# Performance work log

Hardware: AMD Instinct MI355X
Metric: run time of the kernel (lower is better)

## Reference

```python
"""Hybrid streaming-encoder trunk: 4 layers of parallel head groups (multi-scale causal pooling
mixer + Griffin RG-LRU recurrent mixer) sharing one combined input projection and one output
projection, followed by a squared-ReLU MLP, with Hymba-style meta tokens.

Inputs:  x (BATCH, SEQ, D_MODEL) float32 plus learned parameters (stacked over DEPTH).
Output:  (BATCH, SEQ, D_MODEL) float32.
"""
import jax, jax.numpy as jnp
from jax import lax

D_MODEL = 1024
BATCH = 2
SEQ = 8192
DEPTH = 4

N_META = 16
D_MIX = D_MODEL
D_POOL = D_MIX // 2
D_RNN = D_MIX // 2
POOL_WINDOWS = (2, 4, 8, 16)
N_POOL_GROUPS = len(POOL_WINDOWS)
POOL_GROUP_DIM = D_POOL // N_POOL_GROUPS
N_RNN_HEADS = 8
RNN_HEAD_DIM = D_RNN // N_RNN_HEADS
CONV_WIDTH = 4
LRU_C = 8.0
D_IN_PROJ = D_POOL + D_RNN + D_RNN
D_FF = 4 * D_MODEL
EPS = 1e-6


def rms_norm(x, g):
    xf = x.astype(jnp.float32)
    y = xf * lax.rsqrt(jnp.mean(xf * xf, axis=-1, keepdims=True) + EPS)
    return (y * g.astype(jnp.float32)).astype(x.dtype)


def multiscale_pool_mixer(u, pool_w, pool_b, pool_scale):
    """u: (B, T, D_POOL). Per channel group: trailing mean over window k (cumulative-sum form,
    averaged over the frames actually present) minus the token, then a per-group linear map
    and a learned per-channel scale."""
    B, T, _ = u.shape
    uf = u.astype(jnp.float32)
    cs = jnp.concatenate([jnp.zeros((B, 1, D_POOL), jnp.float32), jnp.cumsum(uf, axis=1)], axis=1)
    upper = cs[:, 1:]
    t_idx = jnp.arange(T, dtype=jnp.float32)[None, :, None]
    pooled = []
    for g, k in enumerate(POOL_WINDOWS):
        sl = slice(g * POOL_GROUP_DIM, (g + 1) * POOL_GROUP_DIM)
        cs_g = cs[:, :, sl]
        lower = jnp.pad(cs_g[:, :T + 1 - k], ((0, 0), (k - 1, 0), (0, 0)))
        count = jnp.minimum(t_idx + 1.0, float(k))
        pooled.append((upper[:, :, sl] - lower) / count)
    pooled = jnp.concatenate(pooled, axis=-1) - uf
    pg = pooled.astype(u.dtype).reshape(B, T, N_POOL_GROUPS, POOL_GROUP_DIM)
    mapped = jnp.einsum('btgi,gij->btgj', pg, pool_w).reshape(B, T, D_POOL) + pool_b
    return mapped * pool_scale


def rglru_mixer(u, gate, conv_w, conv_b, gate_r_w, gate_r_b, gate_i_w, gate_i_b, lru_lambda):
    """Griffin recurrent branch. u, gate: (B, T, D_RNN)."""
    B, T, _ = u.shape
    upad = jnp.pad(u, ((0, 0), (CONV_WIDTH - 1, 0), (0, 0)))
    xc = conv_b + sum(upad[:, k:k + T] * conv_w[k] for k in range(CONV_WIDTH))
    xh = xc.reshape(B, T, N_RNN_HEADS, RNN_HEAD_DIM)
    r = jax.nn.sigmoid((jnp.einsum('bthi,hij->bthj', xh, gate_r_w).reshape(B, T, D_RNN) + gate_r_b).astype(jnp.float32))
    i = jax.nn.sigmoid((jnp.einsum('bthi,hij->bthj', xh, gate_i_w).reshape(B, T, D_RNN) + gate_i_b).astype(jnp.float32))
    log_a = -LRU_C * r * jax.nn.softplus(-lru_lambda.astype(jnp.float32))
    a = jnp.exp(log_a)
    mult = jnp.sqrt(-jnp.expm1(2.0 * log_a))
    b = mult * (i * xc.astype(jnp.float32))

    def combine(left, right):
        a_l, b_l = left
        a_r, b_r = right
        return a_l * a_r, a_r * b_l + b_r

    _, h = lax.associative_scan(combine, (a, b), axis=1)
    return h.astype(u.dtype) * jax.nn.gelu(gate)


def hybrid_mixer(xn, w_in, pool_w, pool_b, pool_scale, conv_w, conv_b, gate_r_w, gate_r_b,
                 gate_i_w, gate_i_b, lru_lambda, group_norm_g, w_out):
    proj = xn @ w_in
    u_pool = proj[..., :D_POOL]
    u_rnn = proj[..., D_POOL:D_POOL + D_RNN]
    u_gate = proj[..., D_POOL + D_RNN:]
    y_pool = multiscale_pool_mixer(u_pool, pool_w, pool_b, pool_scale)
    y_rnn = rglru_mixer(u_rnn, u_gate, conv_w, conv_b, gate_r_w, gate_r_b, gate_i_w, gate_i_b, lru_lambda)
    y = jnp.concatenate([rms_norm(y_pool, group_norm_g[:D_POOL]),
                         rms_norm(y_rnn, group_norm_g[D_POOL:])], axis=-1)
    return y @ w_out


def sq_relu_mlp(xn, w_up, w_down):
    h = jax.nn.relu(xn @ w_up)
    return (h * h) @ w_down


def setup_inputs(seed: int = 0) -> dict:
    key = jax.random.key(seed)
    ks = jax.random.split(key, 24)
    f32 = jnp.float32
    nrm = lambda k, shape, s: jax.random.normal(k, shape, f32) * s
    a0 = jax.random.uniform(ks[11], (DEPTH, D_RNN), f32, 0.9, 0.999)
    p = a0 ** (1.0 / LRU_C)
    lru_lambda = jnp.log(p) - jnp.log1p(-p)
    return {
        "x": nrm(ks[0], (BATCH, SEQ, D_MODEL), 1.0),
        "meta_tokens": nrm(ks[1], (N_META, D_MODEL), 1.0),
        "mix_norm_g": 1.0 + nrm(ks[2], (DEPTH, D_MODEL), 0.1),
        "w_in": nrm(ks[3], (DEPTH, D_MODEL, D_IN_PROJ), D_MODEL ** -0.5),
        "pool_w": nrm(ks[4], (DEPTH, N_POOL_GROUPS, POOL_GROUP_DIM, POOL_GROUP_DIM), POOL_GROUP_DIM ** -0.5),
        "pool_b": nrm(ks[5], (DEPTH, D_POOL), 0.02),
        "pool_scale": 0.5 + nrm(ks[6], (DEPTH, D_POOL), 0.1),
        "conv_w": nrm(ks[7], (DEPTH, CONV_WIDTH, D_RNN), CONV_WIDTH ** -0.5),
        "conv_b": nrm(ks[8], (DEPTH, D_RNN), 0.02),
        "gate_r_w": nrm(ks[9], (DEPTH, N_RNN_HEADS, RNN_HEAD_DIM, RNN_HEAD_DIM), RNN_HEAD_DIM ** -0.5),
        "gate_r_b": nrm(ks[10], (DEPTH, D_RNN), 0.02),
        "gate_i_w": nrm(ks[12], (DEPTH, N_RNN_HEADS, RNN_HEAD_DIM, RNN_HEAD_DIM), RNN_HEAD_DIM ** -0.5),
        "gate_i_b": nrm(ks[13], (DEPTH, D_RNN), 0.02),
        "lru_lambda": lru_lambda,
        "group_norm_g": 1.0 + nrm(ks[14], (DEPTH, D_MIX), 0.1),
        "w_out": nrm(ks[15], (DEPTH, D_MIX, D_MODEL), D_MIX ** -0.5),
        "mlp_norm_g": 1.0 + nrm(ks[16], (DEPTH, D_MODEL), 0.1),
        "w_up": nrm(ks[17], (DEPTH, D_MODEL, D_FF), D_MODEL ** -0.5),
        "w_down": nrm(ks[18], (DEPTH, D_FF, D_MODEL), D_FF ** -0.5),
        "final_norm_g": 1.0 + nrm(ks[19], (D_MODEL,), 0.1),
    }


def reference(x, meta_tokens, mix_norm_g, w_in, pool_w, pool_b, pool_scale, conv_w, conv_b,
              gate_r_w, gate_r_b, gate_i_w, gate_i_b, lru_lambda, group_norm_g, w_out,
              mlp_norm_g, w_up, w_down, final_norm_g):
    B = x.shape[0]
    meta = jnp.broadcast_to(meta_tokens.astype(x.dtype)[None], (B, N_META, D_MODEL))
    h = jnp.concatenate([meta, x], axis=1)
    for l in range(DEPTH):
        h = h + hybrid_mixer(rms_norm(h, mix_norm_g[l]), w_in[l], pool_w[l], pool_b[l], pool_scale[l],
                             conv_w[l], conv_b[l], gate_r_w[l], gate_r_b[l], gate_i_w[l], gate_i_b[l],
                             lru_lambda[l], group_norm_g[l], w_out[l])
        h = h + sq_relu_mlp(rms_norm(h, mlp_norm_g[l]), w_up[l], w_down[l])
    h = rms_norm(h, final_norm_g)
    return h[:, N_META:]
```

## Files before the change

kernel.hip:

```cpp
#include <hip/hip_runtime.h>
#include <hip/hip_cooperative_groups.h>
#include <cstdio>
#include <cstdint>
namespace cg = cooperative_groups;
namespace pg8 {
#define PG8_LAS __attribute__((address_space(3)))
typedef unsigned short bf16_t;
typedef short bf16x8 __attribute__((ext_vector_type(8)));
typedef float f32x4 __attribute__((ext_vector_type(4)));
typedef unsigned u32x4 __attribute__((ext_vector_type(4)));
constexpr int BM = 256, BK = 64, HALF = 128, HTB = HALF * BK * 2  , STAGE_BYTES = 8 * HTB, NXCD = 8, WGM = 8;

__host__ __device__ __forceinline__ int lds_byte(int r, int c) { const int st = (r >> 4) * 2 + (c >> 5), rr = r & 15, cc = c & 31, ob = rr * 64 + cc * 2; return st * 1024 + (ob ^ (((ob >> 9) & 1) << 5)); }
__host__ __device__ __forceinline__ void stage_rc(int b, int& R, int& C) { const int st = b / 1024, sb = b % 1024, swz = sb ^ (((sb >> 9) & 1) << 5); R = (st >> 1) * 16 + swz / 64; C = (st & 1) * 32 + (swz % 64) / 2; }
__host__ __device__ __forceinline__ int perm32(int rho) { const int n = rho >> 4, i = rho & 15; return 8 * (i >> 2) + 4 * n + (i & 3); }

struct Unit { int pm, pn; };
struct Gemm { const bf16_t* A; const bf16_t* Bt; int M, N, K, gap; };

struct StaticOrder {
    int nM, nN, nwg, G, c;
    __host__ __device__ void init(int M, int N, int G_, int c_) { nM = M / BM; nN = N / BM; nwg = nM * nN; G = G_; c = c_; }
    __host__ __device__ bool next(int i, Unit& u) const {
        const long L = (long)i * G + c; if (L >= nwg) return false;
// ... 116 lines not shown
    PG8_BAR;
    if constexpr (Epi::AFTER_DRAIN) { E.fused(acc, cur, wr, wc, fr, fq, lds, wid, lane); S.done(cur); }
#undef PG8_SA
#undef PG8_SB
#undef PG8_STAGE
#undef PG8_LDA
#undef PG8_LDB
#undef PG8_MMA
#undef PG8_WAIT_V
#undef PG8_WAIT_L
#undef PG8_BAR
#undef PG8_SCHED
}
}

#define LAS __attribute__((address_space(3)))
typedef unsigned short bf16;
typedef unsigned u32x4 __attribute__((ext_vector_type(4)));
typedef unsigned u32x2 __attribute__((ext_vector_type(2)));
typedef float f32x4 __attribute__((ext_vector_type(4)));
typedef short bf16x8 __attribute__((ext_vector_type(8)));
constexpr int D = 1024, SEQ = 8192, NB = 2, NMETA = 16, TT = SEQ + NMETA, M = NB * SEQ, DEPTH = 4, DIN = 1536, FF = 4096, DH = 512;
constexpr float EPS = 1e-6f;
constexpr size_t MiB = 1u << 20;
constexpr size_t WS_CTL = 0;
constexpr size_t WS_POOLW = 1 * MiB, WS_GR = WS_POOLW + 512 * 1024, WS_GI = WS_GR + 256 * 1024;
constexpr size_t WS_SP = 2 * MiB, WS_HMETA = WS_SP + 64 * 1024, WS_MIDMETA = WS_HMETA + 64 * 1024;
constexpr size_t WS_SS = 3 * MiB, WS_CARA = 4 * MiB, WS_CARH = WS_CARA + 512 * 1024;
constexpr size_t WS_W = 8 * MiB, W_LAYER = 21 * MiB, W_IN = 0, W_OUT = 3 * MiB, W_UP = 5 * MiB, W_DOWN = 13 * MiB;
constexpr size_t WS_HB = 92 * MiB, WS_MID = 124 * MiB;
constexpr size_t WS_PROJ = WS_MID, WS_Y = WS_MID + 48 * MiB + 256 * 1024, WS_HL = WS_Y + 32 * MiB + 256 * 1024, WS_P = WS_HL + 32 * MiB + 256 * 1024, WS_END = 256 * MiB;
static_assert(WS_PROJ + (size_t)NB * TT * DIN * 2 <= WS_Y && WS_Y + (size_t)NB * TT * D * 2 <= WS_HL && WS_HL + (size_t)NB * TT * DH * 4 <= WS_P && WS_P + (size_t)NB * TT * DH * 2 <= WS_END, "ws map");
static_assert(WS_W + DEPTH * W_LAYER <= WS_HB && WS_HB + (size_t)M * D * 2 <= WS_MID && WS_MID + (size_t)M * FF * 2 <= WS_END, "ws map 2");
constexpr int LDS_BYTES = 131072 + 16384;

struct Params {
    const float* in[20];
    float* out;
    unsigned char* ws;
};

__device__ __forceinline__ unsigned cvt_pk(float lo, float hi) { return pg8::cvt_pk_bf16(lo, hi); }
__device__ __forceinline__ float bf_lo(unsigned w) { return __builtin_bit_cast(float, w << 16); }
__device__ __forceinline__ float bf_hi(unsigned w) { return __builtin_bit_cast(float, w & 0xffff0000u); }
__device__ __forceinline__ void unpack8(const u32x4 w, float (&f)[8]) {
    f[0] = bf_lo(w.x); f[1] = bf_hi(w.x); f[2] = bf_lo(w.y); f[3] = bf_hi(w.y); f[4] = bf_lo(w.z); f[5] = bf_hi(w.z); f[6] = bf_lo(w.w); f[7] = bf_hi(w.w);
}
__device__ __forceinline__ u32x4 pack8(const float (&f)[8]) { u32x4 w; w.x = cvt_pk(f[0], f[1]); w.y = cvt_pk(f[2], f[3]); w.z = cvt_pk(f[4], f[5]); w.w = cvt_pk(f[6], f[7]); return w; }
__device__ __forceinline__ float wave_sum(float v) {
#pragma unroll
    for (int o = 1; o < 64; o <<= 1) v += __shfl_xor(v, o);
    return v;
}
template <int CTRL> __device__ __forceinline__ float dppf(float old, float src) {
    return __builtin_bit_cast(float, __builtin_amdgcn_update_dpp(__builtin_bit_cast(int, old), __builtin_bit_cast(int, src), CTRL, 0xf, 0xf, false));
}
template <int DD> __device__ __forceinline__ float shiftd(float cur, float prev) {
    const float t = dppf<0x100 + (16 - DD)>(0.f, prev);
    return dppf<0x110 + DD>(t, cur);
}
__device__ __forceinline__ float sigm(float v) { return __builtin_amdgcn_rcpf(1.0f + __expf(-v)); }
__device__ __forceinline__ int outchan(int n, int rho) { return 32 * (n >> 1) + 8 * (rho >> 2) + 4 * (n & 1) + (rho & 3); }

__device__ __forceinline__ float row_rstd(const float* ss, int r) {
    const f32x4* s4 = (const f32x4*)(ss + (size_t)r * 16);
    const f32x4 a = s4[0], b = s4[1], c = s4[2], d = s4[3];
    const float s = ((a.x + a.y) + (a.z + a.w)) + ((b.x + b.y) + (b.z + b.w)) + ((c.x + c.y) + (c.z + c.w)) + ((d.x + d.y) + (d.z + d.w));
// ... 133 lines not shown
            const bf16x8 bfr = *(const bf16x8*)(Bt + (size_t)(n0 + fr) * K + kk + 8 * fq);
            acc = __builtin_amdgcn_mfma_f32_16x16x32_bf16(bfr, af, acc, 0, 0, 0);
        }
        ssq += __shfl_xor(ssq, 16); ssq += __shfl_xor(ssq, 32);
        LAS float* rp = red + (wid * 64 + lane) * 5;
        rp[0] = acc[0]; rp[1] = acc[1]; rp[2] = acc[2]; rp[3] = acc[3]; rp[4] = ssq;
        __syncthreads();
        if (wid == 0) {
            float a0 = 0.f, a1 = 0.f, a2 = 0.f, a3 = 0.f, sq = 0.f;
#pragma unroll
            for (int w = 0; w < 8; ++w) { const LAS float* q = red + (w * 64 + lane) * 5; a0 += q[0]; a1 += q[1]; a2 += q[2]; a3 += q[3]; sq += q[4]; }
            const int col = n0 + 4 * fq;
            if (MODE == 1) { f32x4* hp = (f32x4*)(hm + fr * D + col); f32x4 h = *hp; h.x += a0; h.y += a1; h.z += a2; h.w += a3; *hp = h; }
            else {
                const float rs = 1.0f / sqrtf(sq * (1.0f / D) + EPS); a0 *= rs; a1 *= rs; a2 *= rs; a3 *= rs;
                if (MODE == 0) { u32x2 w; w.x = cvt_pk(a0, a1); w.y = cvt_pk(a2, a3); bf16* pr = (bf16*)(p.ws + WS_PROJ);
                    *(u32x2*)(pr + (size_t)fr * DIN + col) = w; *(u32x2*)(pr + (size_t)(TT + fr) * DIN + col) = w; }
                else { a0 = fmaxf(a0, 0.f); a1 = fmaxf(a1, 0.f); a2 = fmaxf(a2, 0.f); a3 = fmaxf(a3, 0.f);
                    u32x2 w; w.x = cvt_pk(a0 * a0, a1 * a1); w.y = cvt_pk(a2 * a2, a3 * a3); *(u32x2*)((bf16*)(p.ws + WS_MIDMETA) + (size_t)fr * FF + col) = w; }
            }
        }
        __syncthreads();
    }
}

__device__ __forceinline__ void m1_phase(const Params& p, LAS unsigned char* lds, int G, int l) {
    int tid_ = threadIdx.x; asm volatile("" : "+v"(tid_));
    const int tid = tid_, lane = tid & 63, wid = __builtin_amdgcn_readfirstlane(tid >> 6), fr = lane & 15, fq = lane >> 4;
    LAS float* cst = (LAS float*)lds;
    for (int i = tid; i < 8 * DH; i += 512) { const int row = i >> 9, ch = i & 511; float v;
        if (row < 4) v = p.in[7][(l * 4 + row) * DH + ch]; else if (row == 4) v = p.in[8][l * DH + ch]; else if (row == 5) v = p.in[10][l * DH + ch];
        else if (row == 6) v = p.in[12][l * DH + ch]; else v = ((const float*)(p.ws + WS_SP))[l * DH + ch];
        cst[i] = v; }
    __syncthreads();
    const bf16* proj = (const bf16*)(p.ws + WS_PROJ);
    const bf16* Wr = (const bf16*)(p.ws + WS_GR) + (size_t)(l * 8 + wid) * 4096; const bf16* Wi = (const bf16*)(p.ws + WS_GI) + (size_t)(l * 8 + wid) * 4096;
    float* hl = (float*)(p.ws + WS_HL); bf16* Pp = (bf16*)(p.ws + WS_P);
    float* carA = (float*)(p.ws + WS_CARA); float* carH = (float*)(p.ws + WS_CARH);
    for (int unit = blockIdx.x; unit < 256; unit += G) {
        const int b = unit >> 7, c = unit & 127, t0 = c ? NMETA + 64 * c : 0, NM = c ? 4 : 5;
        float Hc[16], Pc[16];
#pragma unroll
        for (int k = 0; k < 16; ++k) { Hc[k] = 0.f; Pc[k] = 1.f; }
#pragma unroll 1
        for (int m = 0; m < NM; ++m) {
            const int t = t0 + 16 * m + fr; const size_t rowg = (size_t)b * TT + t;
            float xc[2][8]; bf16x8 frag[2];
#pragma unroll
            for (int ks = 0; ks < 2; ++ks) {
                const int chb = wid * 64 + 32 * ks + 8 * fq;
                { const f32x4 c0 = *(const LAS f32x4*)(cst + 4 * DH + chb), c1 = *(const LAS f32x4*)(cst + 4 * DH + chb + 4);
                  xc[ks][0] = c0.x; xc[ks][1] = c0.y; xc[ks][2] = c0.z; xc[ks][3] = c0.w; xc[ks][4] = c1.x; xc[ks][5] = c1.y; xc[ks][6] = c1.z; xc[ks][7] = c1.w; }
#pragma unroll
                for (int d = 0; d < 4; ++d) {
                    const int tt = t - 3 + d;
                    u32x4 raw = {0u, 0u, 0u, 0u};
                    if (tt >= 0) raw = *(const u32x4*)(proj + ((size_t)b * TT + tt) * DIN + DH + chb);
                    float u[8]; unpack8(raw, u);
                    const f32x4 w0 = *(const LAS f32x4*)(cst + d * DH + chb), w1 = *(const LAS f32x4*)(cst + d * DH + chb + 4);
                    xc[ks][0] += u[0] * w0.x; xc[ks][1] += u[1] * w0.y; xc[ks][2] += u[2] * w0.z; xc[ks][3] += u[3] * w0.w;
                    xc[ks][4] += u[4] * w1.x; xc[ks][5] += u[5] * w1.y; xc[ks][6] += u[6] * w1.z; xc[ks][7] += u[7] * w1.w;
                }
                frag[ks] = __builtin_bit_cast(bf16x8, pack8(xc[ks]));
            }
            f32x4 ar[4], ai[4];
#pragma unroll
            for (int n = 0; n < 4; ++n) { ar[n] = (f32x4){0.f, 0.f, 0.f, 0.f}; ai[n] = (f32x4){0.f, 0.f, 0.f, 0.f};
#pragma unroll
                for (int ks = 0; ks < 2; ++ks) {
                    const bf16x8 wr_ = *(const bf16x8*)(Wr + outchan(n, fr) * 64 + 32 * ks + 8 * fq), wi_ = *(const bf16x8*)(Wi + outchan(n, fr) * 64 + 32 * ks + 8 * fq);
                    ar[n] = __builtin_amdgcn_mfma_f32_16x16x32_bf16(wr_, frag[ks], ar[n], 0, 0, 0);
                    ai[n] = __builtin_amdgcn_mfma_f32_16x16x32_bf16(wi_, frag[ks], ai[n], 0, 0, 0);
                } }
            float Aa[16], Bb[16];
#pragma unroll
            for (int n = 0; n < 4; ++n) {
                const int cho = wid * 64 + 32 * (n >> 1) + 8 * fq + 4 * (n & 1);
                const f32x4 rb = *(const LAS f32x4*)(cst + 5 * DH + cho), ib = *(const LAS f32x4*)(cst + 6 * DH + cho), spv = *(const LAS f32x4*)(cst + 7 * DH + cho);
#pragma unroll
                for (int jj = 0; jj < 4; ++jj) {
                    const float r = sigm(ar[n][jj] + rb[jj]), ig = sigm(ai[n][jj] + ib[jj]);
                    const float la = -8.0f * r * spv[jj], a = __expf(la), x2 = 2.0f * la;
                    const float m2s = -x2 * (1.0f + x2 * (0.5f + x2 * (0.16666667f + x2 * 0.041666668f))), m2 = (x2 > -0.0625f) ? m2s : 1.0f - a * a;
                    Aa[n * 4 + jj] = a; Bb[n * 4 + jj] = sqrtf(m2) * ig * xc[n >> 1][4 * (n & 1) + jj];
                }
            }
#pragma unroll
            for (int k = 0; k < 16; ++k) {
                float A = Aa[k], B = Bb[k], Ap, Bq;
                Ap = dppf<0x111>(1.f, A); Bq = dppf<0x111>(0.f, B); B = fmaf(A, Bq, B); A *= Ap;
                Ap = dppf<0x112>(1.f, A); Bq = dppf<0x112>(0.f, B); B = fmaf(A, Bq, B); A *= Ap;
                Ap = dppf<0x114>(1.f, A); Bq = dppf<0x114>(0.f, B); B = fmaf(A, Bq, B); A *= Ap;
                Ap = dppf<0x118>(1.f, A); Bq = dppf<0x118>(0.f, B); B = fmaf(A, Bq, B); A *= Ap;
                Bb[k] = fmaf(A, Hc[k], B); Aa[k] = A * Pc[k];
            }
#pragma unroll
            for (int ks = 0; ks < 2; ++ks) {
                const size_t o = rowg * DH + wid * 64 + 32 * ks + 8 * fq;
                *(f32x4*)(hl + o) = (f32x4){Bb[8 * ks + 0], Bb[8 * ks + 1], Bb[8 * ks + 2], Bb[8 * ks + 3]};
                *(f32x4*)(hl + o + 4) = (f32x4){Bb[8 * ks + 4], Bb[8 * ks + 5], Bb[8 * ks + 6], Bb[8 * ks + 7]};
                u32x4 w; w.x = cvt_pk(Aa[8 * ks + 0], Aa[8 * ks + 1]); w.y = cvt_pk(Aa[8 * ks + 2], Aa[8 * ks + 3]); w.z = cvt_pk(Aa[8 * ks + 4], Aa[8 * ks + 5]); w.w = cvt_pk(Aa[8 * ks + 6], Aa[8 * ks + 7]);
                *(u32x4*)(Pp + o) = w;
            }
            const int src = (lane & 48) | 15;
#pragma unroll
            for (int k = 0; k < 16; ++k) { Hc[k] = __shfl(Bb[k], src); Pc[k] = __shfl(Aa[k], src); }
        }
        if (fr == 0) {
#pragma unroll
            for (int ks = 0; ks < 2; ++ks) {
                const size_t o = (size_t)(b * 128 + c) * DH + wid * 64 + 32 * ks + 8 * fq;
                *(f32x4*)(carA + o) = (f32x4){Pc[8 * ks + 0], Pc[8 * ks + 1], Pc[8 * ks + 2], Pc[8 * ks + 3]}; *(f32x4*)(carA + o + 4) = (f32x4){Pc[8 * ks + 4], Pc[8 * ks + 5], Pc[8 * ks + 6], Pc[8 * ks + 7]};
                *(f32x4*)(carH + o) = (f32x4){Hc[8 * ks + 0], Hc[8 * ks + 1], Hc[8 * ks + 2], Hc[8 * ks + 3]}; *(f32x4*)(carH + o + 4) = (f32x4){Hc[8 * ks + 4], Hc[8 * ks + 5], Hc[8 * ks + 6], Hc[8 * ks + 7]};
            }
        }
    }
    __syncthreads();
}

__device__ __forceinline__ void m2_phase(const Params& p, LAS unsigned char* lds, int G, int l) {
    int tid_ = threadIdx.x; asm volatile("" : "+v"(tid_));
    const int tid = tid_, lane = tid & 63, wid = __builtin_amdgcn_readfirstlane(tid >> 6), fr = lane & 15, fq = lane >> 4;
    LAS float* segA = (LAS float*)lds; LAS float* segH = (LAS float*)(lds + 8192); LAS float* carr = (LAS float*)(lds + 16384);
    LAS float* red1 = (LAS float*)(lds + 18432); LAS float* red2 = (LAS float*)(lds + 21504);
    const bf16* proj = (const bf16*)(p.ws + WS_PROJ); bf16* Y = (bf16*)(p.ws + WS_Y);
    const float* hl = (const float*)(p.ws + WS_HL); const bf16* Pp = (const bf16*)(p.ws + WS_P);
    const float* carA = (const float*)(p.ws + WS_CARA); const float* carH = (const float*)(p.ws + WS_CARH);
    const int g = wid >> 1, half = wid & 1, kwin = 2 << g;
    const bf16* Wp = (const bf16*)(p.ws + WS_POOLW) + (size_t)(l * 4 + g) * 16384;
    const float* pbias = p.in[5] + l * DH; const float* pscale = p.in[6] + l * DH;
    for (int unit = blockIdx.x; unit < 256; unit += G) {
        const int b = unit >> 7, c = unit & 127, t0 = c ? NMETA + 64 * c : 0, NM = c ? 4 : 5;
        {
            const int q = (c + 3) >> 2, seg = tid >> 7, cgi = tid & 127, jlo = seg * q, jhi = (jlo + q < c) ? jlo + q : c;
            f32x4 A = {1.f, 1.f, 1.f, 1.f}, H = {0.f, 0.f, 0.f, 0.f};
            for (int j = jlo; j < jhi; ++j) { const f32x4 a = *(const f32x4*)(carA + (size_t)(b * 128 + j) * DH + 4 * cgi), hh = *(const f32x4*)(carH + (size_t)(b * 128 + j) * DH + 4 * cgi); H = a * H + hh; A = A * a; }
            *(LAS f32x4*)(segA + seg * DH + 4 * cgi) = A; *(LAS f32x4*)(segH + seg * DH + 4 * cgi) = H;
        }
        __syncthreads();
        { float cy = 0.f;
#pragma unroll
          for (int s = 0; s < 4; ++s) cy = segA[s * DH + tid] * cy + segH[s * DH + tid];
          carr[tid] = cy; }
        __syncthreads();
        {
            float cr[16];
#pragma unroll
            for (int ks = 0; ks < 2; ++ks) { const f32x4 c0 = *(const LAS f32x4*)(carr + wid * 64 + 32 * ks + 8 * fq), c1 = *(const LAS f32x4*)(carr + wid * 64 + 32 * ks + 8 * fq + 4);
                cr[8 * ks + 0] = c0.x; cr[8 * ks + 1] = c0.y; cr[8 * ks + 2] = c0.z; cr[8 * ks + 3] = c0.w; cr[8 * ks + 4] = c1.x; cr[8 * ks + 5] = c1.y; cr[8 * ks + 6] = c1.z; cr[8 * ks + 7] = c1.w; }
#pragma unroll 1
            for (int pass = 0; pass < 2; ++pass) {
#pragma unroll 1
                for (int m = 0; m < NM; ++m) {
                    const int t = t0 + 16 * m + fr; const size_t rowg = (size_t)b * TT + t; float s = 0.f; float rs = 0.f;
                    if (pass) { const f32x4 r0 = *(const LAS f32x4*)(red1 + (16 * m + fr) * 8), r1 = *(const LAS f32x4*)(red1 + (16 * m + fr) * 8 + 4);
                        rs = 1.0f / sqrtf((((r0.x + r0.y) + (r0.z + r0.w)) + ((r1.x + r1.y) + (r1.z + r1.w))) * (1.0f / DH) + EPS); }
#pragma unroll
                    for (int ks = 0; ks < 2; ++ks) {
                        const int ch = wid * 64 + 32 * ks + 8 * fq; const size_t o = rowg * DH + ch;
                        const f32x4 h0 = *(const f32x4*)(hl + o), h1 = *(const f32x4*)(hl + o + 4);
                        const u32x4 pw = *(const u32x4*)(Pp + o), gw = *(const u32x4*)(proj + rowg * DIN + 2 * DH + ch);
                        float pf[8], gt[8], yy[8]; unpack8(pw, pf); unpack8(gw, gt);
                        const float hh[8] = {h0.x, h0.y, h0.z, h0.w, h1.x, h1.y, h1.z, h1.w};
#pragma unroll
                        for (int e = 0; e < 8; ++e) {
                            const float hv = fmaf(pf[e], cr[8 * ks + e], hh[e]), x = gt[e];
                            const float ge = x * __builtin_amdgcn_rcpf(1.0f + __expf(-1.5957691216f * (x + 0.044715f * x * x * x)));
                            const float y = hv * ge; yy[e] = y * rs; s = fmaf(y, y, s);
                        }
                        if (pass) *(u32x4*)(Y + rowg * D + DH + ch) = pack8(yy);
                    }
                    if (!pass) { s += __shfl_xor(s, 16); s += __shfl_xor(s, 32); if (fq == 0) red1[(16 * m + fr) * 8 + wid] = s; }
                }
                if (!pass) __syncthreads();
            }
        }
        {
            bf16x8 pfr[5][4];
#pragma unroll
            for (int ks = 0; ks < 4; ++ks) {
                const int chb = g * 128 + 32 * ks + 8 * fq;
                float pu[8], p2[8], p4[8], p8[8];
                if (c) { const u32x4 raw = *(const u32x4*)(proj + ((size_t)b * TT + t0 - 16 + fr) * DIN + chb); unpack8(raw, pu);
#pragma unroll
                    for (int e = 0; e < 8; ++e) { p2[e] = pu[e] + dppf<0x111>(0.f, pu[e]); p4[e] = p2[e] + dppf<0x112>(0.f, p2[e]); p8[e] = p4[e] + dppf<0x114>(0.f, p4[e]); } }
                else {
#pragma unroll
                    for (int e = 0; e < 8; ++e) { pu[e] = 0.f; p2[e] = 0.f; p4[e] = 0.f; p8[e] = 0.f; } }
#pragma unroll
                for (int m = 0; m < 5; ++m) if (m < NM) {
                    const int t = t0 + 16 * m + fr; const size_t rowg = (size_t)b * TT + t;
                    const u32x4 raw = *(const u32x4*)(proj + rowg * DIN + chb); float u[8], po[8]; unpack8(raw, u);
                    const int cnt = (t + 1 < kwin) ? t + 1 : kwin; const float rc = 1.0f / (float)cnt;
#pragma unroll
                    for (int e = 0; e < 8; ++e) {
                        const float s2 = u[e] + shiftd<1>(u[e], pu[e]), s4 = s2 + shiftd<2>(s2, p2[e]), s8 = s4 + shiftd<4>(s4, p4[e]), s16 = s8 + shiftd<8>(s8, p8[e]);
                        const float win = g == 0 ? s2 : (g == 1 ? s4 : (g == 2 ? s8 : s16));
                        po[e] = fmaf(win, rc, -u[e]); pu[e] = u[e]; p2[e] = s2; p4[e] = s4; p8[e] = s8;
                    }
                    pfr[m][ks] = __builtin_bit_cast(bf16x8, pack8(po));
                }
            }
#pragma unroll 1
            for (int pass = 0; pass < 2; ++pass) {
#pragma unroll
                for (int m = 0; m < 5; ++m) if (m < NM) {
                    const int t = t0 + 16 * m + fr; const size_t rowg = (size_t)b * TT + t; float s = 0.f, rs = 0.f;
                    if (pass) { const f32x4 r0 = *(const LAS f32x4*)(red2 + (16 * m + fr) * 8), r1 = *(const LAS f32x4*)(red2 + (16 * m + fr) * 8 + 4);
                        rs = 1.0f / sqrtf((((r0.x + r0.y) + (r0.z + r0.w)) + ((r1.x + r1.y) + (r1.z + r1.w))) * (1.0f / DH) + EPS); }
#pragma unroll
                    for (int np = 0; np < 2; ++np) {
                        f32x4 o2[2];
#pragma unroll
                        for (int nn = 0; nn < 2; ++nn) { const int n = 2 * np + nn;
                            f32x4 acc = {0.f, 0.f, 0.f, 0.f};
#pragma unroll
                            for (int ks = 0; ks < 4; ++ks) { const bf16x8 wf = *(const bf16x8*)(Wp + (size_t)(64 * half + outchan(n, fr)) * 128 + 32 * ks + 8 * fq);
                                acc = __builtin_amdgcn_mfma_f32_16x16x32_bf16(wf, pfr[m][ks], acc, 0, 0, 0); }
                            const int col = g * 128 + 64 * half + 32 * np + 8 * fq + 4 * nn;
                            const f32x4 pb = *(const f32x4*)(pbias + col), ps = *(const f32x4*)(pscale + col);
                            acc = (acc + pb) * ps; s += (acc.x * acc.x + acc.y * acc.y) + (acc.z * acc.z + acc.w * acc.w); o2[nn] = acc * rs; }
                        if (pass) { u32x4 w; w.x = cvt_pk(o2[0].x, o2[0].y); w.y = cvt_pk(o2[0].z, o2[0].w); w.z = cvt_pk(o2[1].x, o2[1].y); w.w = cvt_pk(o2[1].z, o2[1].w);
                            *(u32x4*)(Y + rowg * D + g * 128 + 64 * half + 32 * np + 8 * fq) = w; }
                    }
                    if (!pass) { s += __shfl_xor(s, 16); s += __shfl_xor(s, 32); if (fq == 0) red2[(16 * m + fr) * 8 + wid] = s; }
                }
                if (!pass) __syncthreads();
            }
        }
    }
    __syncthreads();
}

__device__ __forceinline__ void final_norm(const Params& p, int G) {
    int tid_ = threadIdx.x; asm volatile("" : "+v"(tid_));
    const int tid = tid_, lane = tid & 63, wid = tid >> 6; const int gw = blockIdx.x * 8 + wid, NGW = G * 8;
    const f32x4* gp = (const f32x4*)p.in[19] + lane; f32x4 gg[4];
#pragma unroll
    for (int j = 0; j < 4; ++j) gg[j] = gp[64 * j];
    for (int m = gw; m < M; m += NGW) {
        f32x4* xr = (f32x4*)(p.out + (size_t)m * D) + lane; f32x4 v[4]; float s = 0.f;
#pragma unroll
        for (int j = 0; j < 4; ++j) { v[j] = xr[64 * j]; s += (v[j].x * v[j].x + v[j].y * v[j].y) + (v[j].z * v[j].z + v[j].w * v[j].w); }
        const float rs = 1.0f / sqrtf(wave_sum(s) * (1.0f / D) + EPS);
#pragma unroll
        for (int j = 0; j < 4; ++j) xr[64 * j] = v[j] * rs * gg[j];
    }
}

#define XB_TMO      128
#define XB_XCNT(j)  (256  + 64 * (j))
#define XB_XSUB(j)  (1280 + 64 * (j))
#define XB_XGEN(j)  (2304 + 64 * (j))
#define XB_TOP      3328
#define XB_TOPGEN   3392
#define XCD_BAR_WORDS 3456
#define XB_SPIN_CAP (1u << 18)

__device__ __forceinline__ unsigned xb_ld(unsigned* p)              { return __hip_atomic_load(p, __ATOMIC_RELAXED, __HIP_MEMORY_SCOPE_AGENT); }
__device__ __forceinline__ unsigned xb_add(unsigned* p, unsigned v) { return __hip_atomic_fetch_add(p, v, __ATOMIC_RELAXED, __HIP_MEMORY_SCOPE_AGENT); }
__device__ __forceinline__ unsigned xb_xcc_id() { return (unsigned)__builtin_amdgcn_s_getreg((3 << 11) | 20) & 0xFu; }
#define XB_SPIN(cond, bar) do { unsigned _sp = 0; while (cond) { __builtin_amdgcn_s_sleep(1); \
// ... 38 lines not shown
            asm volatile("s_waitcnt vmcnt(0)" ::: "memory");
            const unsigned og = xb_add(&bar[XB_TOP], 1u);
            const unsigned tg = og / nx;
            if (og + 1u == (tg + 1u) * nx) xb_add(&bar[XB_TOPGEN], 1u);
            else XB_SPIN(xb_ld(&bar[XB_TOPGEN]) == tg, bar);
            __builtin_amdgcn_fence(__ATOMIC_ACQUIRE, "agent");
            xb_add(&bar[XB_XGEN(b.x)], 1u);
            asm volatile("s_waitcnt vmcnt(0)" ::: "memory");
        } else {
            XB_SPIN(xb_ld(&bar[XB_XGEN(b.x)]) == gen, bar);
            __builtin_amdgcn_fence(__ATOMIC_ACQUIRE, "agent");
            asm volatile("s_waitcnt vmcnt(0)" ::: "memory");
        }
    }
    __syncthreads();
}

#ifndef PROBE_SYNC2
#define PROBE_SYNC2 0
#endif
#ifndef PROBE_M1X2
#define PROBE_M1X2 0
#endif
#ifndef PROBE_M2X2
#define PROBE_M2X2 0
#endif
#define GSYNC() do { xcd_barrier(xbar); if (PROBE_SYNC2) xcd_barrier(xbar); } while (0)
__global__ void __launch_bounds__(512, 2) fwd_megakernel(Params p) {
    extern __shared__ __attribute__((aligned(16))) unsigned char lds_raw[];
    LAS unsigned char* lds = (LAS unsigned char*)lds_raw;
    cg::grid_group grid = cg::this_grid();
    const int G = gridDim.x;
    unsigned char* ws = p.ws;
    volatile LAS unsigned* xst = (volatile LAS unsigned*)(lds + 131072 + 1024);
    if (threadIdx.x < 2) xst[threadIdx.x] = 0u;
    __syncthreads();
    XcdBarrier xbar = xcd_barrier_post((unsigned*)(ws + WS_CTL), xst);
    bf16* hb = (bf16*)(ws + WS_HB); bf16* proj = (bf16*)(ws + WS_PROJ); bf16* Y = (bf16*)(ws + WS_Y); bf16* mid = (bf16*)(ws + WS_MID); float* ss = (float*)(ws + WS_SS);
#ifndef NO_PRO
    prologue(p, lds, G);
#endif
    grid.sync();
#pragma unroll 1
    for (int l = 0; l < DEPTH; ++l) {
        const unsigned char* wl = ws + WS_W + (size_t)l * W_LAYER;
        const bf16* in_t = (const bf16*)(wl + W_IN); const bf16* out_t = (const bf16*)(wl + W_OUT); const bf16* up_t = (const bf16*)(wl + W_UP); const bf16* down_t = (const bf16*)(wl + W_DOWN);
#ifndef NO_GIN
        { pg8::Gemm g{hb, in_t, M, DIN, D, 0}; pg8::StaticOrder S; S.init(M, DIN, G, (int)blockIdx.x); EpiIn E{proj, ss};
          pg8::gemm_phase<EpiIn, pg8::StaticOrder, true, true>(lds, g, S, E); }
#endif
#ifndef NO_META
        meta_tasks<0>(p, lds, G, nullptr, 0, in_t, D, DIN / 16);
#endif
        GSYNC();
#ifndef NO_M1
        m1_phase(p, lds, G, l);
        if (PROBE_M1X2) m1_phase(p, lds, G, l);
#endif
        GSYNC();
#ifndef NO_M2
        m2_phase(p, lds, G, l);
        if (PROBE_M2X2) m2_phase(p, lds, G, l);
#endif
        GSYNC();
#ifndef NO_GOUT
        { pg8::Gemm g{Y, out_t, M, D, D, NMETA}; pg8::StaticOrder S; S.init(M, D, G, (int)blockIdx.x); EpiRes E{l == 0 ? p.in[0] : p.out, p.out, hb, ss};
          pg8::gemm_phase<EpiRes, pg8::StaticOrder, false, true>(lds, g, S, E); }
// ... 45 lines not shown
```

Before: 2.377 ms.

## Restructure recurrence phases: LDS gate weights, prefetched conv inputs, split single-pass norm rounds

Result: faster. 2.232 ms (-6.1%).

```diff
diff --git a/kernel.hip b/kernel.hip
--- a/kernel.hip
+++ b/kernel.hip
@@ -172,7 +172,8 @@
 constexpr size_t WS_PROJ = WS_MID, WS_Y = WS_MID + 48 * MiB + 256 * 1024, WS_HL = WS_Y + 32 * MiB + 256 * 1024, WS_P = WS_HL + 32 * MiB + 256 * 1024, WS_END = 256 * MiB;
 static_assert(WS_PROJ + (size_t)NB * TT * DIN * 2 <= WS_Y && WS_Y + (size_t)NB * TT * D * 2 <= WS_HL && WS_HL + (size_t)NB * TT * DH * 4 <= WS_P && WS_P + (size_t)NB * TT * DH * 2 <= WS_END, "ws map");
 static_assert(WS_W + DEPTH * W_LAYER <= WS_HB && WS_HB + (size_t)M * D * 2 <= WS_MID && WS_MID + (size_t)M * FF * 2 <= WS_END, "ws map 2");
-constexpr int LDS_BYTES = 131072 + 16384;
+constexpr int LDS_XST = 147456;
+constexpr int LDS_BYTES = 147456 + 1024;
 
 struct Params {
     const float* in[20];
@@ -372,9 +373,16 @@
         if (row < 4) v = p.in[7][(l * 4 + row) * DH + ch]; else if (row == 4) v = p.in[8][l * DH + ch]; else if (row == 5) v = p.in[10][l * DH + ch];
         else if (row == 6) v = p.in[12][l * DH + ch]; else v = ((const float*)(p.ws + WS_SP))[l * DH + ch];
         cst[i] = v; }
-    __syncthreads();
     const bf16* proj = (const bf16*)(p.ws + WS_PROJ);
     const bf16* Wr = (const bf16*)(p.ws + WS_GR) + (size_t)(l * 8 + wid) * 4096; const bf16* Wi = (const bf16*)(p.ws + WS_GI) + (size_t)(l * 8 + wid) * 4096;
+    LAS bf16x8* wl = (LAS bf16x8*)(lds + 16384 + wid * 16384) + lane;
+#pragma unroll
+    for (int n = 0; n < 4; ++n)
+#pragma unroll
+        for (int ks = 0; ks < 2; ++ks) {
+            wl[((n * 2 + ks) * 2 + 0) * 64] = *(const bf16x8*)(Wr + outchan(n, fr) * 64 + 32 * ks + 8 * fq);
+            wl[((n * 2 + ks) * 2 + 1) * 64] = *(const bf16x8*)(Wi + outchan(n, fr) * 64 + 32 * ks + 8 * fq); }
+    __syncthreads();
     float* hl = (float*)(p.ws + WS_HL); bf16* Pp = (bf16*)(p.ws + WS_P);
     float* carA = (float*)(p.ws + WS_CARA); float* carH = (float*)(p.ws + WS_CARH);
     for (int unit = blockIdx.x; unit < 256; unit += G) {
@@ -382,9 +390,21 @@
         float Hc[16], Pc[16];
 #pragma unroll
         for (int k = 0; k < 16; ++k) { Hc[k] = 0.f; Pc[k] = 1.f; }
+        u32x4 raw[2][4];
+#pragma unroll
+        for (int ks = 0; ks < 2; ++ks)
+#pragma unroll
+            for (int d = 0; d < 4; ++d) { const int tt = t0 + fr - 3 + d; raw[ks][d] = (u32x4){0u, 0u, 0u, 0u};
+                if (tt >= 0) raw[ks][d] = *(const u32x4*)(proj + ((size_t)b * TT + tt) * DIN + DH + wid * 64 + 32 * ks + 8 * fq); }
 #pragma unroll 1
         for (int m = 0; m < NM; ++m) {
             const int t = t0 + 16 * m + fr; const size_t rowg = (size_t)b * TT + t;
+            u32x4 nraw[2][4];
+#pragma unroll
+            for (int ks = 0; ks < 2; ++ks)
+#pragma unroll
+                for (int d = 0; d < 4; ++d) { nraw[ks][d] = (u32x4){0u, 0u, 0u, 0u};
+                    if (m + 1 < NM) nraw[ks][d] = *(const u32x4*)(proj + ((size_t)b * TT + t + 13 + d) * DIN + DH + wid * 64 + 32 * ks + 8 * fq); }
             float xc[2][8]; bf16x8 frag[2];
 #pragma unroll
             for (int ks = 0; ks < 2; ++ks) {
@@ -393,13 +413,11 @@
                   xc[ks][0] = c0.x; xc[ks][1] = c0.y; xc[ks][2] = c0.z; xc[ks][3] = c0.w; xc[ks][4] = c1.x; xc[ks][5] = c1.y; xc[ks][6] = c1.z; xc[ks][7] = c1.w; }
 #pragma unroll
                 for (int d = 0; d < 4; ++d) {
-                    const int tt = t - 3 + d;
-                    u32x4 raw = {0u, 0u, 0u, 0u};
-                    if (tt >= 0) raw = *(const u32x4*)(proj + ((size_t)b * TT + tt) * DIN + DH + chb);
-                    float u[8]; unpack8(raw, u);
+                    float u[8]; unpack8(raw[ks][d], u);
                     const f32x4 w0 = *(const LAS f32x4*)(cst + d * DH + chb), w1 = *(const LAS f32x4*)(cst + d * DH + chb + 4);
                     xc[ks][0] += u[0] * w0.x; xc[ks][1] += u[1] * w0.y; xc[ks][2] += u[2] * w0.z; xc[ks][3] += u[3] * w0.w;
                     xc[ks][4] += u[4] * w1.x; xc[ks][5] += u[5] * w1.y; xc[ks][6] += u[6] * w1.z; xc[ks][7] += u[7] * w1.w;
+                    raw[ks][d] = nraw[ks][d];
                 }
                 frag[ks] = __builtin_bit_cast(bf16x8, pack8(xc[ks]));
             }
@@ -408,7 +426,7 @@
             for (int n = 0; n < 4; ++n) { ar[n] = (f32x4){0.f, 0.f, 0.f, 0.f}; ai[n] = (f32x4){0.f, 0.f, 0.f, 0.f};
 #pragma unroll
                 for (int ks = 0; ks < 2; ++ks) {
-                    const bf16x8 wr_ = *(const bf16x8*)(Wr + outchan(n, fr) * 64 + 32 * ks + 8 * fq), wi_ = *(const bf16x8*)(Wi + outchan(n, fr) * 64 + 32 * ks + 8 * fq);
+                    const bf16x8 wr_ = wl[((n * 2 + ks) * 2 + 0) * 64], wi_ = wl[((n * 2 + ks) * 2 + 1) * 64];
                     ar[n] = __builtin_amdgcn_mfma_f32_16x16x32_bf16(wr_, frag[ks], ar[n], 0, 0, 0);
                     ai[n] = __builtin_amdgcn_mfma_f32_16x16x32_bf16(wi_, frag[ks], ai[n], 0, 0, 0);
                 } }
@@ -422,7 +440,7 @@
                     const float r = sigm(ar[n][jj] + rb[jj]), ig = sigm(ai[n][jj] + ib[jj]);
                     const float la = -8.0f * r * spv[jj], a = __expf(la), x2 = 2.0f * la;
                     const float m2s = -x2 * (1.0f + x2 * (0.5f + x2 * (0.16666667f + x2 * 0.041666668f))), m2 = (x2 > -0.0625f) ? m2s : 1.0f - a * a;
-                    Aa[n * 4 + jj] = a; Bb[n * 4 + jj] = sqrtf(m2) * ig * xc[n >> 1][4 * (n & 1) + jj];
+                    Aa[n * 4 + jj] = a; Bb[n * 4 + jj] = __builtin_amdgcn_sqrtf(m2) * ig * xc[n >> 1][4 * (n & 1) + jj];
                 }
             }
 #pragma unroll
@@ -458,11 +476,104 @@
     __syncthreads();
 }
 
+
+template <int NMR> __device__ __forceinline__ void m2_rnn_round(const float* hl, const bf16* Pp, const bf16* proj, bf16* Y, LAS float* red1, const float (&cr)[16], int b, int t0, int mbase, int wid, int fr, int fq) {
+    f32x4 hv4[NMR][2][2]; u32x4 pw[NMR][2], gw[NMR][2];
+#pragma unroll
+    for (int m = 0; m < NMR; ++m)
+#pragma unroll
+        for (int ks = 0; ks < 2; ++ks) { const size_t rowg = (size_t)b * TT + t0 + 16 * (mbase + m) + fr; const int ch = wid * 64 + 32 * ks + 8 * fq; const size_t o = rowg * DH + ch;
+            hv4[m][ks][0] = *(const f32x4*)(hl + o); hv4[m][ks][1] = *(const f32x4*)(hl + o + 4); pw[m][ks] = *(const u32x4*)(Pp + o); gw[m][ks] = *(const u32x4*)(proj + rowg * DIN + 2 * DH + ch); }
+    float y[NMR][16];
+#pragma unroll
+    for (int m = 0; m < NMR; ++m) { float s = 0.f;
+#pragma unroll
+        for (int ks = 0; ks < 2; ++ks) { float pf[8], gt[8]; unpack8(pw[m][ks], pf); unpack8(gw[m][ks], gt);
+            const float hh[8] = {hv4[m][ks][0].x, hv4[m][ks][0].y, hv4[m][ks][0].z, hv4[m][ks][0].w, hv4[m][ks][1].x, hv4[m][ks][1].y, hv4[m][ks][1].z, hv4[m][ks][1].w};
+#pragma unroll
+            for (int e = 0; e < 8; ++e) { const float hv = fmaf(pf[e], cr[8 * ks + e], hh[e]), x = gt[e];
+                const float ge = x * __builtin_amdgcn_rcpf(1.0f + __expf(-1.5957691216f * (x + 0.044715f * x * x * x)));
+                const float yy = hv * ge; y[m][8 * ks + e] = yy; s = fmaf(yy, yy, s); } }
+        s += __shfl_xor(s, 16); s += __shfl_xor(s, 32);
+        if (fq == 0) red1[(16 * (mbase + m) + fr) * 8 + wid] = s; }
+    __syncthreads();
+#pragma unroll
+    for (int m = 0; m < NMR; ++m) { const size_t rowg = (size_t)b * TT + t0 + 16 * (mbase + m) + fr;
+        const f32x4 r0 = *(const LAS f32x4*)(red1 + (16 * (mbase + m) + fr) * 8), r1 = *(const LAS f32x4*)(red1 + (16 * (mbase + m) + fr) * 8 + 4);
+        const float rs = __builtin_amdgcn_rsqf((((r0.x + r0.y) + (r0.z + r0.w)) + ((r1.x + r1.y) + (r1.z + r1.w))) * (1.0f / DH) + EPS);
+#pragma unroll
+        for (int ks = 0; ks < 2; ++ks) { float yy[8];
+#pragma unroll
+            for (int e = 0; e < 8; ++e) yy[e] = y[m][8 * ks + e] * rs;
+            *(u32x4*)(Y + rowg * D + DH + wid * 64 + 32 * ks + 8 * fq) = pack8(yy); } }
+}
+
+
+template <int NMR> __device__ __forceinline__ void m2_pool_round(const bf16* proj, bf16* Y, const bf16* Wp, const float* pbias, const float* pscale, LAS float* red2,
+                                                                  int b, int t0, int mbase, int g, int half, int kwin, int wid, int fr, int fq) {
+    const int tb = t0 + 16 * mbase;
+    bf16x8 pfr[NMR][4];
+#pragma unroll
+    for (int ks = 0; ks < 4; ++ks) {
+        const int chb = g * 128 + 32 * ks + 8 * fq;
+        float pu[8], p2[8], p4[8], p8[8];
+        if (tb) { const u32x4 raw = *(const u32x4*)(proj + ((size_t)b * TT + tb - 16 + fr) * DIN + chb); unpack8(raw, pu);
+#pragma unroll
+            for (int e = 0; e < 8; ++e) { p2[e] = pu[e] + dppf<0x111>(0.f, pu[e]); p4[e] = p2[e] + dppf<0x112>(0.f, p2[e]); p8[e] = p4[e] + dppf<0x114>(0.f, p4[e]); } }
+        else {
+#pragma unroll
+            for (int e = 0; e < 8; ++e) { pu[e] = 0.f; p2[e] = 0.f; p4[e] = 0.f; p8[e] = 0.f; } }
+#pragma unroll
+        for (int m = 0; m < NMR; ++m) {
+            const int t = tb + 16 * m + fr; const size_t rowg = (size_t)b * TT + t;
+            const u32x4 raw = *(const u32x4*)(proj + rowg * DIN + chb); float u[8], po[8]; unpack8(raw, u);
+            const int cnt = (t + 1 < kwin) ? t + 1 : kwin; const float rc = __builtin_amdgcn_rcpf((float)cnt);
+#pragma unroll
+            for (int e = 0; e < 8; ++e) {
+                const float s2 = u[e] + shiftd<1>(u[e], pu[e]), s4 = s2 + shiftd<2>(s2, p2[e]), s8 = s4 + shiftd<4>(s4, p4[e]), s16 = s8 + shiftd<8>(s8, p8[e]);
+                const float win = g == 0 ? s2 : (g == 1 ? s4 : (g == 2 ? s8 : s16));
+                po[e] = fmaf(win, rc, -u[e]); pu[e] = u[e]; p2[e] = s2; p4[e] = s4; p8[e] = s8;
+            }
+            pfr[m][ks] = __builtin_bit_cast(bf16x8, pack8(po));
+        }
+    }
+    bf16x8 wfr[4][4];
+#pragma unroll
+    for (int n = 0; n < 4; ++n)
+#pragma unroll
+        for (int ks = 0; ks < 4; ++ks) wfr[n][ks] = *(const bf16x8*)(Wp + (size_t)(64 * half + outchan(n, fr)) * 128 + 32 * ks + 8 * fq);
+#pragma unroll 1
+    for (int pass = 0; pass < 2; ++pass) {
+#pragma unroll
+        for (int m = 0; m < NMR; ++m) {
+            const int t = tb + 16 * m + fr; const size_t rowg = (size_t)b * TT + t; float s = 0.f, rs = 0.f;
+            if (pass) { const f32x4 r0 = *(const LAS f32x4*)(red2 + (16 * (mbase + m) + fr) * 8), r1 = *(const LAS f32x4*)(red2 + (16 * (mbase + m) + fr) * 8 + 4);
+                rs = __builtin_amdgcn_rsqf((((r0.x + r0.y) + (r0.z + r0.w)) + ((r1.x + r1.y) + (r1.z + r1.w))) * (1.0f / DH) + EPS); }
+#pragma unroll
+            for (int np = 0; np < 2; ++np) {
+                f32x4 o2[2];
+#pragma unroll
+                for (int nn = 0; nn < 2; ++nn) { const int n = 2 * np + nn;
+                    f32x4 acc = {0.f, 0.f, 0.f, 0.f};
+#pragma unroll
+                    for (int ks = 0; ks < 4; ++ks) acc = __builtin_amdgcn_mfma_f32_16x16x32_bf16(wfr[n][ks], pfr[m][ks], acc, 0, 0, 0);
+                    const int col = g * 128 + 64 * half + 32 * np + 8 * fq + 4 * nn;
+                    const f32x4 pb = *(const f32x4*)(pbias + col), ps = *(const f32x4*)(pscale + col);
+                    acc = (acc + pb) * ps; s += (acc.x * acc.x + acc.y * acc.y) + (acc.z * acc.z + acc.w * acc.w); o2[nn] = acc * rs; }
+                if (pass) { u32x4 w; w.x = cvt_pk(o2[0].x, o2[0].y); w.y = cvt_pk(o2[0].z, o2[0].w); w.z = cvt_pk(o2[1].x, o2[1].y); w.w = cvt_pk(o2[1].z, o2[1].w);
+                    *(u32x4*)(Y + rowg * D + g * 128 + 64 * half + 32 * np + 8 * fq) = w; }
+            }
+            if (!pass) { s += __shfl_xor(s, 16); s += __shfl_xor(s, 32); if (fq == 0) red2[(16 * (mbase + m) + fr) * 8 + wid] = s; }
+        }
+        if (!pass) __syncthreads();
+    }
+}
+
 __device__ __forceinline__ void m2_phase(const Params& p, LAS unsigned char* lds, int G, int l) {
     int tid_ = threadIdx.x; asm volatile("" : "+v"(tid_));
     const int tid = tid_, lane = tid & 63, wid = __builtin_amdgcn_readfirstlane(tid >> 6), fr = lane & 15, fq = lane >> 4;
-    LAS float* segA = (LAS float*)lds; LAS float* segH = (LAS float*)(lds + 8192); LAS float* carr = (LAS float*)(lds + 16384);
-    LAS float* red1 = (LAS float*)(lds + 18432); LAS float* red2 = (LAS float*)(lds + 21504);
+    LAS float* segA = (LAS float*)lds; LAS float* segH = (LAS float*)(lds + 16384); LAS float* carr = (LAS float*)(lds + 32768);
+    LAS float* red1 = (LAS float*)(lds + 34816); LAS float* red2 = (LAS float*)(lds + 37888);
     const bf16* proj = (const bf16*)(p.ws + WS_PROJ); bf16* Y = (bf16*)(p.ws + WS_Y);
     const float* hl = (const float*)(p.ws + WS_HL); const bf16* Pp = (const bf16*)(p.ws + WS_P);
     const float* carA = (const float*)(p.ws + WS_CARA); const float* carH = (const float*)(p.ws + WS_CARH);
@@ -472,15 +583,23 @@
     for (int unit = blockIdx.x; unit < 256; unit += G) {
         const int b = unit >> 7, c = unit & 127, t0 = c ? NMETA + 64 * c : 0, NM = c ? 4 : 5;
         {
-            const int q = (c + 3) >> 2, seg = tid >> 7, cgi = tid & 127, jlo = seg * q, jhi = (jlo + q < c) ? jlo + q : c;
-            f32x4 A = {1.f, 1.f, 1.f, 1.f}, H = {0.f, 0.f, 0.f, 0.f};
-            for (int j = jlo; j < jhi; ++j) { const f32x4 a = *(const f32x4*)(carA + (size_t)(b * 128 + j) * DH + 4 * cgi), hh = *(const f32x4*)(carH + (size_t)(b * 128 + j) * DH + 4 * cgi); H = a * H + hh; A = A * a; }
-            *(LAS f32x4*)(segA + seg * DH + 4 * cgi) = A; *(LAS f32x4*)(segH + seg * DH + 4 * cgi) = H;
+            const int q = (c + 7) >> 3, jlo = wid * q, jhi = (jlo + q < c) ? jlo + q : c;
+            f32x4 A0 = {1.f, 1.f, 1.f, 1.f}, A1 = A0, H0 = {0.f, 0.f, 0.f, 0.f}, H1 = H0;
+            for (int j = jlo; j < jhi; j += 8) {
+                f32x4 a0[8], a1[8], h0[8], h1[8];
+#pragma unroll
+                for (int i = 0; i < 8; ++i) { const int jj = (j + i < jhi) ? j + i : jhi - 1; const size_t o = (size_t)(b * 128 + jj) * DH + 8 * lane;
+                    a0[i] = *(const f32x4*)(carA + o); a1[i] = *(const f32x4*)(carA + o + 4); h0[i] = *(const f32x4*)(carH + o); h1[i] = *(const f32x4*)(carH + o + 4); }
+#pragma unroll
+                for (int i = 0; i < 8; ++i) if (j + i < jhi) { H0 = a0[i] * H0 + h0[i]; A0 = A0 * a0[i]; H1 = a1[i] * H1 + h1[i]; A1 = A1 * a1[i]; }
+            }
+            *(LAS f32x4*)(segA + wid * DH + 8 * lane) = A0; *(LAS f32x4*)(segA + wid * DH + 8 * lane + 4) = A1;
+            *(LAS f32x4*)(segH + wid * DH + 8 * lane) = H0; *(LAS f32x4*)(segH + wid * DH + 8 * lane + 4) = H1;
         }
         __syncthreads();
         { float cy = 0.f;
 #pragma unroll
-          for (int s = 0; s < 4; ++s) cy = segA[s * DH + tid] * cy + segH[s * DH + tid];
+          for (int s8 = 0; s8 < 8; ++s8) cy = segA[s8 * DH + tid] * cy + segH[s8 * DH + tid];
           carr[tid] = cy; }
         __syncthreads();
         {
@@ -488,86 +607,11 @@
 #pragma unroll
             for (int ks = 0; ks < 2; ++ks) { const f32x4 c0 = *(const LAS f32x4*)(carr + wid * 64 + 32 * ks + 8 * fq), c1 = *(const LAS f32x4*)(carr + wid * 64 + 32 * ks + 8 * fq + 4);
                 cr[8 * ks + 0] = c0.x; cr[8 * ks + 1] = c0.y; cr[8 * ks + 2] = c0.z; cr[8 * ks + 3] = c0.w; cr[8 * ks + 4] = c1.x; cr[8 * ks + 5] = c1.y; cr[8 * ks + 6] = c1.z; cr[8 * ks + 7] = c1.w; }
-#pragma unroll 1
-            for (int pass = 0; pass < 2; ++pass) {
-#pragma unroll 1
-                for (int m = 0; m < NM; ++m) {
-                    const int t = t0 + 16 * m + fr; const size_t rowg = (size_t)b * TT + t; float s = 0.f; float rs = 0.f;
-                    if (pass) { const f32x4 r0 = *(const LAS f32x4*)(red1 + (16 * m + fr) * 8), r1 = *(const LAS f32x4*)(red1 + (16 * m + fr) * 8 + 4);
-                        rs = 1.0f / sqrtf((((r0.x + r0.y) + (r0.z + r0.w)) + ((r1.x + r1.y) + (r1.z + r1.w))) * (1.0f / DH) + EPS); }
-#pragma unroll
-                    for (int ks = 0; ks < 2; ++ks) {
-                        const int ch = wid * 64 + 32 * ks + 8 * fq; const size_t o = rowg * DH + ch;
-                        const f32x4 h0 = *(const f32x4*)(hl + o), h1 = *(const f32x4*)(hl + o + 4);
-                        const u32x4 pw = *(const u32x4*)(Pp + o), gw = *(const u32x4*)(proj + rowg * DIN + 2 * DH + ch);
-                        float pf[8], gt[8], yy[8]; unpack8(pw, pf); unpack8(gw, gt);
-                        const float hh[8] = {h0.x, h0.y, h0.z, h0.w, h1.x, h1.y, h1.z, h1.w};
-#pragma unroll
-                        for (int e = 0; e < 8; ++e) {
-                            const float hv = fmaf(pf[e], cr[8 * ks + e], hh[e]), x = gt[e];
-                            const float ge = x * __builtin_amdgcn_rcpf(1.0f + __expf(-1.5957691216f * (x + 0.044715f * x * x * x)));
-                            const float y = hv * ge; yy[e] = y * rs; s = fmaf(y, y, s);
-                        }
-                        if (pass) *(u32x4*)(Y + rowg * D + DH + ch) = pack8(yy);
-                    }
-                    if (!pass) { s += __shfl_xor(s, 16); s += __shfl_xor(s, 32); if (fq == 0) red1[(16 * m + fr) * 8 + wid] = s; }
-                }
-                if (!pass) __syncthreads();
-            }
-        }
-        {
-            bf16x8 pfr[5][4];
-#pragma unroll
-            for (int ks = 0; ks < 4; ++ks) {
-                const int chb = g * 128 + 32 * ks + 8 * fq;
-                float pu[8], p2[8], p4[8], p8[8];
-                if (c) { const u32x4 raw = *(const u32x4*)(proj + ((size_t)b * TT + t0 - 16 + fr) * DIN + chb); unpack8(raw, pu);
-#pragma unroll
-                    for (int e = 0; e < 8; ++e) { p2[e] = pu[e] + dppf<0x111>(0.f, pu[e]); p4[e] = p2[e] + dppf<0x112>(0.f, p2[e]); p8[e] = p4[e] + dppf<0x114>(0.f, p4[e]); } }
-                else {
-#pragma unroll
-                    for (int e = 0; e < 8; ++e) { pu[e] = 0.f; p2[e] = 0.f; p4[e] = 0.f; p8[e] = 0.f; } }
-#pragma unroll
-                for (int m = 0; m < 5; ++m) if (m < NM) {
-                    const int t = t0 + 16 * m + fr; const size_t rowg = (size_t)b * TT + t;
-                    const u32x4 raw = *(const u32x4*)(proj + rowg * DIN + chb); float u[8], po[8]; unpack8(raw, u);
-                    const int cnt = (t + 1 < kwin) ? t + 1 : kwin; const float rc = 1.0f / (float)cnt;
-#pragma unroll
-                    for (int e = 0; e < 8; ++e) {
-                        const float s2 = u[e] + shiftd<1>(u[e], pu[e]), s4 = s2 + shiftd<2>(s2, p2[e]), s8 = s4 + shiftd<4>(s4, p4[e]), s16 = s8 + shiftd<8>(s8, p8[e]);
-                        const float win = g == 0 ? s2 : (g == 1 ? s4 : (g == 2 ? s8 : s16));
-                        po[e] = fmaf(win, rc, -u[e]); pu[e] = u[e]; p2[e] = s2; p4[e] = s4; p8[e] = s8;
-                    }
-                    pfr[m][ks] = __builtin_bit_cast(bf16x8, pack8(po));
-                }
-            }
-#pragma unroll 1
-            for (int pass = 0; pass < 2; ++pass) {
-#pragma unroll
-                for (int m = 0; m < 5; ++m) if (m < NM) {
-                    const int t = t0 + 16 * m + fr; const size_t rowg = (size_t)b * TT + t; float s = 0.f, rs = 0.f;
-                    if (pass) { const f32x4 r0 = *(const LAS f32x4*)(red2 + (16 * m + fr) * 8), r1 = *(const LAS f32x4*)(red2 + (16 * m + fr) * 8 + 4);
-                        rs = 1.0f / sqrtf((((r0.x + r0.y) + (r0.z + r0.w)) + ((r1.x + r1.y) + (r1.z + r1.w))) * (1.0f / DH) + EPS); }
-#pragma unroll
-                    for (int np = 0; np < 2; ++np) {
-                        f32x4 o2[2];
-#pragma unroll
-                        for (int nn = 0; nn < 2; ++nn) { const int n = 2 * np + nn;
-                            f32x4 acc = {0.f, 0.f, 0.f, 0.f};
-#pragma unroll
-                            for (int ks = 0; ks < 4; ++ks) { const bf16x8 wf = *(const bf16x8*)(Wp + (size_t)(64 * half + outchan(n, fr)) * 128 + 32 * ks + 8 * fq);
-                                acc = __builtin_amdgcn_mfma_f32_16x16x32_bf16(wf, pfr[m][ks], acc, 0, 0, 0); }
-                            const int col = g * 128 + 64 * half + 32 * np + 8 * fq + 4 * nn;
-                            const f32x4 pb = *(const f32x4*)(pbias + col), ps = *(const f32x4*)(pscale + col);
-                            acc = (acc + pb) * ps; s += (acc.x * acc.x + acc.y * acc.y) + (acc.z * acc.z + acc.w * acc.w); o2[nn] = acc * rs; }
-                        if (pass) { u32x4 w; w.x = cvt_pk(o2[0].x, o2[0].y); w.y = cvt_pk(o2[0].z, o2[0].w); w.z = cvt_pk(o2[1].x, o2[1].y); w.w = cvt_pk(o2[1].z, o2[1].w);
-                            *(u32x4*)(Y + rowg * D + g * 128 + 64 * half + 32 * np + 8 * fq) = w; }
-                    }
-                    if (!pass) { s += __shfl_xor(s, 16); s += __shfl_xor(s, 32); if (fq == 0) red2[(16 * m + fr) * 8 + wid] = s; }
-                }
-                if (!pass) __syncthreads();
-            }
-        }
+            m2_rnn_round<4>(hl, Pp, proj, Y, red1, cr, b, t0, 0, wid, fr, fq);
+            if (NM == 5) m2_rnn_round<1>(hl, Pp, proj, Y, red1, cr, b, t0, 4, wid, fr, fq);
+        }
+        m2_pool_round<4>(proj, Y, Wp, pbias, pscale, red2, b, t0, 0, g, half, kwin, wid, fr, fq);
+        if (NM == 5) m2_pool_round<1>(proj, Y, Wp, pbias, pscale, red2, b, t0, 4, g, half, kwin, wid, fr, fq);
     }
     __syncthreads();
 }
@@ -672,7 +716,7 @@
     cg::grid_group grid = cg::this_grid();
     const int G = gridDim.x;
     unsigned char* ws = p.ws;
-    volatile LAS unsigned* xst = (volatile LAS unsigned*)(lds + 131072 + 1024);
+    volatile LAS unsigned* xst = (volatile LAS unsigned*)(lds + LDS_XST);
     if (threadIdx.x < 2) xst[threadIdx.x] = 0u;
     __syncthreads();
     XcdBarrier xbar = xcd_barrier_post((unsigned*)(ws + WS_CTL), xst);
```
